# Kernel tuning notes

Hardware: AMD Instinct MI355X
Metric: run time of the kernel (lower is better)

Reference implementation:

```python
import math
import jax
import jax.numpy as jnp
from jax import lax

D_MODEL = 1024
BATCH = 32
SEQ = 2048
DEPTH = 2
DEC_BATCH = 16
DEC_SEQ = 64
PAST_LEN = 1024

CHUNK = 64
N_MIXERS = 2
N_ATTN_LAYERS = (DEPTH + 1) // 2
N_SSM_LAYERS = DEPTH // 2
N_HEADS = 16
N_KV_HEADS = 4
HEAD_DIM = D_MODEL // N_HEADS
Q_PER_KV = N_HEADS // N_KV_HEADS
QKV_DIM = (N_HEADS + 2 * N_KV_HEADS) * HEAD_DIM
ROT_DIM = HEAD_DIM // 4
ROPE_THETA = 500000.0
WINDOW = 128
BAND_CHUNKS = WINDOW // CHUNK
GROUP_SIZE = 16
N_GROUPS = D_MODEL // GROUP_SIZE
STATE_DIM = 64
D_FF = 2816
CONV_WIDTH = 3
NORM_EPS = 1e-6
NEG_INF = -1e30


def rms_norm(x, g):
    x32 = x.astype(jnp.float32)
    y = x32 * lax.rsqrt(jnp.mean(x32 * x32, axis=-1, keepdims=True) + NORM_EPS) * g.astype(jnp.float32)
    return y.astype(x.dtype)


def partial_rope(x, pos):
    half = ROT_DIM // 2
    inv_freq = jnp.power(jnp.float32(ROPE_THETA), -jnp.arange(half, dtype=jnp.float32) * (2.0 / ROT_DIM))
    ang = pos.astype(jnp.float32)[:, None] * inv_freq[None, :]
    cos = jnp.cos(ang)[None, :, None, :]
    sin = jnp.sin(ang)[None, :, None, :]
    xf = x.astype(jnp.float32)
    x1 = xf[..., :half]
    x2 = xf[..., half:ROT_DIM]
    out = jnp.concatenate([x1 * cos - x2 * sin, x2 * cos + x1 * sin, xf[..., ROT_DIM:]], axis=-1)
    return out.astype(x.dtype)


def qkv_project(h, w_qkv, b_qkv, pos):
    b, t, _ = h.shape
    qkv = h @ w_qkv + b_qkv
    nq = N_HEADS * HEAD_DIM
    nk = N_KV_HEADS * HEAD_DIM
    q = qkv[..., :nq].reshape(b, t, N_HEADS, HEAD_DIM)
    k = qkv[..., nq:nq + nk].reshape(b, t, N_KV_HEADS, HEAD_DIM)
    v = qkv[..., nq + nk:].reshape(b, t, N_KV_HEADS, HEAD_DIM)
    return partial_rope(q, pos), partial_rope(k, pos), v


def sink_softmax(s, sink, mask=None):
    if mask is not None:
        s = jnp.where(mask, s, NEG_INF)
    m = jnp.maximum(jnp.max(s, axis=-1, keepdims=True), sink)
    p = jnp.exp(s - m)
    return p / (jnp.sum(p, axis=-1, keepdims=True) + jnp.exp(sink - m))


def attn_prompt(h, w_qkv, b_qkv, sinks, w_o, b_o):
    b, s_len, _ = h.shape
    n_c = s_len // CHUNK
    q, k, v = qkv_project(h, w_qkv, b_qkv, jnp.arange(s_len))
    qb = q.reshape(b, n_c, CHUNK, N_KV_HEADS, Q_PER_KV, HEAD_DIM)
    pad = ((0, 0), (BAND_CHUNKS * CHUNK, 0), (0, 0), (0, 0))
    kp = jnp.pad(k, pad).reshape(b, n_c + BAND_CHUNKS, CHUNK, N_KV_HEADS, HEAD_DIM)
    vp = jnp.pad(v, pad).reshape(b, n_c + BAND_CHUNKS, CHUNK, N_KV_HEADS, HEAD_DIM)
    kb = jnp.concatenate([kp[:, j:j + n_c] for j in range(BAND_CHUNKS + 1)], axis=2)
    vb = jnp.concatenate([vp[:, j:j + n_c] for j in range(BAND_CHUNKS + 1)], axis=2)
    sc = jnp.einsum('bnqhgd,bnkhd->bnhgqk', qb, kb).astype(jnp.float32) * (HEAD_DIM ** -0.5)
    key_pos = (jnp.arange(n_c)[:, None] - BAND_CHUNKS) * CHUNK + jnp.arange((BAND_CHUNKS + 1) * CHUNK)[None, :]
    mask = (key_pos >= 0)[None, :, None, None, None, :]
    sink = sinks.astype(jnp.float32).reshape(N_KV_HEADS, Q_PER_KV)[None, None, :, :, None, None]
    p = sink_softmax(sc, sink, mask)
    o = jnp.einsum('bnhgqk,bnkhd->bnqhgd', p.astype(vb.dtype), vb).reshape(b, s_len, D_MODEL)
    return o @ w_o + b_o, k[:, -WINDOW:], v[:, -WINDOW:]


def attn_sample(h, ck, cv, w_qkv, b_qkv, sinks, w_o, b_o):
    b, t, _ = h.shape
    q, k, v = qkv_project(h, w_qkv, b_qkv, PAST_LEN + jnp.arange(t))
    kk = jnp.concatenate([ck.astype(k.dtype), k], axis=1)
    vv = jnp.concatenate([cv.astype(v.dtype), v], axis=1)
    qg = q.reshape(b, t, N_KV_HEADS, Q_PER_KV, HEAD_DIM)
    sc = jnp.einsum('bqhgd,bkhd->bhgqk', qg, kk).astype(jnp.float32) * (HEAD_DIM ** -0.5)
    sink = sinks.astype(jnp.float32).reshape(N_KV_HEADS, Q_PER_KV)[None, :, :, None, None]
    p = sink_softmax(sc, sink)
    o = jnp.einsum('bhgqk,bkhd->bqhgd', p.astype(vv.dtype), vv).reshape(b, t, D_MODEL)
    w_rows = ck.shape[1]
    return o @ w_o + b_o, kk[:, -w_rows:], vv[:, -w_rows:]


def _affine_combine(e1, e2):
    ar1, ai1, br1, bi1 = e1
    ar2, ai2, br2, bi2 = e2
    return (ar2 * ar1 - ai2 * ai1,
            ar2 * ai1 + ai2 * ar1,
            ar2 * br1 - ai2 * bi1 + br2,
            ar2 * bi1 + ai2 * br1 + bi2)


def s5_discretize(lam_re, lam_im, log_dt, b_re, b_im):
    lr = lam_re.astype(jnp.float32)
    li = lam_im.astype(jnp.float32)
    dt = jnp.exp(log_dt.astype(jnp.float32))[:, None]
    mag = jnp.exp(lr * dt)
    lbar_re = mag * jnp.cos(li * dt)
    lbar_im = mag * jnp.sin(li * dt)
    nr = lbar_re - 1.0
    ni = lbar_im
    den = lr * lr + li * li
    cr = (nr * lr + ni * li) / den
    ci = (ni * lr - nr * li) / den
    br = b_re.astype(jnp.float32)
    bi = b_im.astype(jnp.float32)
    bbar_re = cr[..., None] * br - ci[..., None] * bi
    bbar_im = cr[..., None] * bi + ci[..., None] * br
    return lbar_re, lbar_im, bbar_re, bbar_im


def s5_mixer(h, h0_re, h0_im, lam_re, lam_im, log_dt, b_re, b_im, c_re, c_im, d_skip, w_glu, b_glu):
    b, t, _ = h.shape
    blk = min(t, CHUNK)
    n_blk = t // blk
    u = h.astype(jnp.float32).reshape(b, n_blk, blk, N_GROUPS, GROUP_SIZE).transpose(1, 0, 2, 3, 4)
    lr, li, bbr, bbi = s5_discretize(lam_re, lam_im, log_dt, b_re, b_im)
    cr = c_re.astype(jnp.float32)
    ci = c_im.astype(jnp.float32)

    def block(carry, u_blk):
        hr, hi = carry
        xr = jnp.einsum('blgi,gpi->blgp', u_blk, bbr)
        xi = jnp.einsum('blgi,gpi->blgp', u_blk, bbi)
        xr = xr.at[:, 0].add(lr * hr - li * hi)
        xi = xi.at[:, 0].add(lr * hi + li * hr)
        ar = jnp.broadcast_to(lr, xr.shape)
        ai = jnp.broadcast_to(li, xi.shape)
        _, _, sr, si = lax.associative_scan(_affine_combine, (ar, ai, xr, xi), axis=1)
        y = jnp.einsum('blgp,gip->blgi', sr, cr) - jnp.einsum('blgp,gip->blgi', si, ci)
        return (sr[:, -1], si[:, -1]), y

    (hr, hi), ys = lax.scan(block, (h0_re.astype(jnp.float32), h0_im.astype(jnp.float32)), u)
    y = ys.transpose(1, 0, 2, 3, 4).reshape(b, t, D_MODEL) + d_skip.astype(jnp.float32) * h.astype(jnp.float32)
    z = jax.nn.gelu(y).astype(h.dtype)
    ag = z @ w_glu + b_glu
    out = ag[..., :D_MODEL] * jax.nn.sigmoid(ag[..., D_MODEL:])
    return out, hr, hi


def conv_ffn(h, prev, w_up, conv_w, conv_b, w_down):
    t = h.shape[1]
    up = h @ w_up
    full = jnp.concatenate([prev.astype(up.dtype), up], axis=1)
    c = conv_b
    for j in range(CONV_WIDTH):
        c = c + conv_w[j] * full[:, j:j + t]
    y = (jax.nn.gelu(c[..., :D_FF]) * c[..., D_FF:]) @ w_down
    return y, full[:, -(CONV_WIDTH - 1):]


def setup_inputs(seed: int = 0) -> dict:
    key = jax.random.key(seed)
    ks = iter(jax.random.split(key, 40))
    f32 = jnp.float32

    def nrm(shape, scale=1.0):
        return jax.random.normal(next(ks), shape, f32) * scale

    na, ns = N_ATTN_LAYERS, N_SSM_LAYERS
    win_rows = min(WINDOW, PAST_LEN)
    lam_im = jnp.pi * jnp.arange(STATE_DIM, dtype=f32)[None, None, :] + nrm((ns, N_GROUPS, STATE_DIM), 0.01)
    return {
        'x_prompt': nrm((BATCH, SEQ, D_MODEL)),
        'x_sample': nrm((DEC_BATCH, DEC_SEQ, D_MODEL)),
        'cache_k': nrm((na, DEC_BATCH, win_rows, N_KV_HEADS, HEAD_DIM)),
        'cache_v': nrm((na, DEC_BATCH, win_rows, N_KV_HEADS, HEAD_DIM)),
        'state_ssm_re': nrm((ns, DEC_BATCH, N_GROUPS, STATE_DIM), 0.5),
        'state_ssm_im': nrm((ns, DEC_BATCH, N_GROUPS, STATE_DIM), 0.5),
        'cache_conv': nrm((DEPTH, DEC_BATCH, CONV_WIDTH - 1, 2 * D_FF)),
        'g_pre_mix': 1.0 + nrm((DEPTH, D_MODEL), 0.05),
        'g_post_mix': 1.0 + nrm((DEPTH, D_MODEL), 0.05),
        'g_pre_ffn': 1.0 + nrm((DEPTH, D_MODEL), 0.05),
        'g_post_ffn': 1.0 + nrm((DEPTH, D_MODEL), 0.05),
        'w_qkv': nrm((na, D_MODEL, QKV_DIM), D_MODEL ** -0.5),
        'b_qkv': nrm((na, QKV_DIM), 0.02),
        'attn_sinks': nrm((na, N_HEADS), 0.5),
        'w_o': nrm((na, D_MODEL, D_MODEL), D_MODEL ** -0.5),
        'b_o': nrm((na, D_MODEL), 0.02),
        'ssm_lam_re': -0.5 + nrm((ns, N_GROUPS, STATE_DIM), 0.01),
        'ssm_lam_im': lam_im,
        'ssm_log_dt': jax.random.uniform(next(ks), (ns, N_GROUPS), f32, math.log(1e-3), math.log(1e-1)),
        'ssm_b_re': nrm((ns, N_GROUPS, STATE_DIM, GROUP_SIZE), (2 * GROUP_SIZE) ** -0.5),
        'ssm_b_im': nrm((ns, N_GROUPS, STATE_DIM, GROUP_SIZE), (2 * GROUP_SIZE) ** -0.5),
        'ssm_c_re': nrm((ns, N_GROUPS, GROUP_SIZE, STATE_DIM), (2 * STATE_DIM) ** -0.5),
        'ssm_c_im': nrm((ns, N_GROUPS, GROUP_SIZE, STATE_DIM), (2 * STATE_DIM) ** -0.5),
        'ssm_d': nrm((ns, D_MODEL)),
        'w_glu': nrm((ns, D_MODEL, 2 * D_MODEL), D_MODEL ** -0.5),
        'b_glu': nrm((ns, 2 * D_MODEL), 0.02),
        'w_up': nrm((DEPTH, D_MODEL, 2 * D_FF), D_MODEL ** -0.5),
        'conv_w': nrm((DEPTH, CONV_WIDTH, 2 * D_FF), CONV_WIDTH ** -0.5),
        'conv_b': nrm((DEPTH, 2 * D_FF), 0.02),
        'w_down': nrm((DEPTH, D_FF, D_MODEL), D_FF ** -0.5),
    }


def reference(x_prompt, x_sample, cache_k, cache_v, state_ssm_re, state_ssm_im, cache_conv,
              g_pre_mix, g_post_mix, g_pre_ffn, g_post_ffn,
              w_qkv, b_qkv, attn_sinks, w_o, b_o,
              ssm_lam_re, ssm_lam_im, ssm_log_dt, ssm_b_re, ssm_b_im, ssm_c_re, ssm_c_im, ssm_d, w_glu, b_glu,
              w_up, conv_w, conv_b, w_down):
    xp, xs = x_prompt, x_sample
    bp = xp.shape[0]
    k_p, v_p, k_s, v_s = [], [], [], []
    re_p, im_p, re_s, im_s = [], [], [], []
    conv_p, conv_s = [], []
    for i in range(DEPTH):
        j = i // N_MIXERS
        hp = rms_norm(xp, g_pre_mix[i])
        hs = rms_norm(xs, g_pre_mix[i])
        if i % N_MIXERS == 0:
            mp, kpi, vpi = attn_prompt(hp, w_qkv[j], b_qkv[j], attn_sinks[j], w_o[j], b_o[j])
            ms, ksi, vsi = attn_sample(hs, cache_k[j], cache_v[j], w_qkv[j], b_qkv[j], attn_sinks[j], w_o[j], b_o[j])
            k_p.append(kpi)
            v_p.append(vpi)
            k_s.append(ksi)
            v_s.append(vsi)
        else:
            ssm_params = (ssm_lam_re[j], ssm_lam_im[j], ssm_log_dt[j], ssm_b_re[j], ssm_b_im[j],
                          ssm_c_re[j], ssm_c_im[j], ssm_d[j], w_glu[j], b_glu[j])
            h0 = jnp.zeros((bp, N_GROUPS, STATE_DIM), jnp.float32)
            mp, hrp, hip = s5_mixer(hp, h0, h0, *ssm_params)
            ms, hrs, his = s5_mixer(hs, state_ssm_re[j], state_ssm_im[j], *ssm_params)
            re_p.append(hrp)
            im_p.append(hip)
            re_s.append(hrs)
# ... rest of the reference not shown
```

## Files before the change

kernel.hip:

```cpp
#include <hip/hip_runtime.h>
#include <hip/hip_cooperative_groups.h>
#include <cstdio>
#include <cstdint>
namespace cg = cooperative_groups;

#define LAS __attribute__((address_space(3)))
typedef unsigned short bf16_t;
typedef short bf16x8 __attribute__((ext_vector_type(8)));
typedef short s16x4 __attribute__((ext_vector_type(4)));
typedef float f32x4 __attribute__((ext_vector_type(4)));
typedef float f32x16 __attribute__((ext_vector_type(16)));
typedef unsigned u32x4 __attribute__((ext_vector_type(4)));
typedef unsigned u32x2 __attribute__((ext_vector_type(2)));

constexpr int DM = 1024, NB = 32, SEQ = 2048, MP = NB * SEQ, DB = 16, DS = 64, MS = DB * DS, MT = MP + MS;
constexpr int QKVD = 1536, FF = 2816, FF2 = 5632, NSEG = MT / 64;
constexpr int KVROWS = MP + DB * 192;
constexpr float EPS = 1e-6f, LOG2E = 1.4426950408889634f, QSCALE = 0.125f * 1.4426950408889634f;
constexpr size_t O_Y = 0, O_KP = (size_t)MT * DM, O_VP = O_KP + (size_t)NB * 128 * 256, O_KS = O_VP + (size_t)NB * 128 * 256, O_VS = O_KS + (size_t)DB * 128 * 256,
                 O_REP = O_VS + (size_t)DB * 128 * 256, O_IMP = O_REP + NB * 4096, O_RES = O_IMP + NB * 4096, O_IMS = O_RES + DB * 4096,
                 O_CP = O_IMS + DB * 4096, O_CS = O_CP + (size_t)2 * NB * 2 * FF2, O_END = O_CS + (size_t)2 * DB * 2 * FF2;
constexpr size_t MiB = 1u << 20;
constexpr size_t WS_WQKV = 1 * MiB, WS_WO = 4 * MiB, WS_WGLU = 6 * MiB, WS_WUP = 10 * MiB, WS_WDN = 32 * MiB, WS_ROPE = 43 * MiB, WS_SS = 44 * MiB,
                 WS_A = 54 * MiB, WS_MB = 185 * MiB, WS_E = 316 * MiB, WS_G = 406 * MiB, WS_Q = WS_G, WS_K = WS_G + 132 * MiB, WS_V = WS_K + 34 * MiB, WS_X16 = WS_G + 358 * MiB, WS_END = WS_X16 + 131 * MiB;
static_assert(WS_WUP + (size_t)2 * FF2 * DM * 2 <= WS_WDN && WS_WDN + (size_t)2 * DM * FF * 2 <= WS_ROPE && WS_SS + (size_t)MT * 32 * 4 <= WS_A, "ws map 1");
static_assert(WS_A + (size_t)MT * DM * 2 <= WS_MB && WS_MB + (size_t)MT * DM * 2 <= WS_E && WS_E + (size_t)NSEG * 4 * FF2 * 4 <= WS_G, "ws map 2");
static_assert(WS_X16 + (size_t)MT * DM * 2 <= WS_END, "ws map 4");
static_assert(WS_Q + (size_t)MT * DM * 2 <= WS_K && WS_K + (size_t)KVROWS * 256 * 2 <= WS_V && WS_V + (size_t)KVROWS * 256 * 2 <= WS_END && WS_G + (size_t)MT * FF * 2 <= WS_END, "ws map 3");

__device__ __forceinline__ unsigned cvt_pk_bf16(float lo, float hi) { unsigned r; asm volatile("v_cvt_pk_bf16_f32 %0, %1, %2" : "=v"(r) : "v"(lo), "v"(hi)); return r; }
__device__ __forceinline__ float bf2f(unsigned short b) { return __uint_as_float((unsigned)b << 16); }
__device__ __forceinline__ float gelu_tanh(float x) {
    const float x2 = x * x, u = x * (0.7978845608f + 0.0356774081f * x2);
    const float e = __builtin_amdgcn_exp2f(-2.885390082f * u);
    return x * __builtin_amdgcn_rcpf(1.0f + e);
}
__device__ __forceinline__ float sigmoid_f(float v) { return __builtin_amdgcn_rcpf(1.0f + __builtin_amdgcn_exp2f(-LOG2E * v)); }
__device__ __forceinline__ float wave_sum(float v) {
#pragma unroll
    for (int o = 1; o < 64; o <<= 1) v += __shfl_xor(v, o);
    return v;
}
template <int CTRL> __device__ __forceinline__ float dpp_f(float x) { return __builtin_bit_cast(float, __builtin_amdgcn_update_dpp(0, __builtin_bit_cast(int, x), CTRL, 0xf, 0xf, false)); }

namespace pg8 {
constexpr int BM = 256, BK = 64, HALF = 128, HTB = HALF * BK * 2, STAGE_BYTES = 8 * HTB, NXCD = 8, WGM = 8;
__host__ __device__ __forceinline__ int lds_byte(int r, int c) { const int st = (r >> 4) * 2 + (c >> 5), rr = r & 15, cc = c & 31, ob = rr * 64 + cc * 2; return st * 1024 + (ob ^ (((ob >> 9) & 1) << 5)); }
__host__ __device__ __forceinline__ void stage_rc(int b, int& R, int& C) { const int st = b / 1024, sb = b % 1024, swz = sb ^ (((sb >> 9) & 1) << 5); R = (st >> 1) * 16 + swz / 64; C = (st & 1) * 32 + (swz % 64) / 2; }
__host__ __device__ __forceinline__ int perm32(int rho) { const int n = rho >> 4, i = rho & 15; return 8 * (i >> 2) + 4 * n + (i & 3); }
struct Unit { int pm, pn; };
struct Gemm { const bf16_t* A; const bf16_t* Bt; int M, N, K; };
struct StaticOrder {
    int nM, nN, nwg, G, c;
    __device__ void init(int M, int N, int G_, int c_) { nM = M / BM; nN = N / BM; nwg = nM * nN; G = G_; c = c_; }
    __device__ bool next(int i, Unit& u) const {
        const long L = (long)i * G + c; if (L >= nwg) return false;
        int wgid = (int)L; { const int q = nwg / NXCD, r = nwg % NXCD, xcd = wgid % NXCD, off = wgid / NXCD; wgid = (xcd < r ? xcd * (q + 1) : r * (q + 1) + (xcd - r) * q) + off; }
        const int nig = WGM * nN, gid = wgid / nig, fm = gid * WGM, gsz = (nM - fm) < WGM ? (nM - fm) : WGM;
        u.pm = fm + ((wgid % nig) % gsz); u.pn = (wgid % nig) / gsz; return true;
    }
};
template <class Epi, bool ALIGN_EPI, bool SP2>
__device__ __forceinline__ void gemm_phase(LAS unsigned char* lds, const Gemm g, const StaticOrder& S, const Epi& E) {
    const int tid = threadIdx.x, wid = __builtin_amdgcn_readfirstlane(tid >> 6), lane = tid & 63, wr = wid >> 2, wc = wid & 3, fr = lane & 15, fq = lane >> 4;
    const int K = g.K, nt = K / BK;
    unsigned voffA[2], voffB[2];
#pragma unroll
    for (int i = 0; i < 2; ++i) { int R, C; stage_rc(tid * 16 + i * 8192, R, C); const int Rb = Epi::PERM ? ((R & ~31) + perm32(R & 31)) : R;
        voffA[i] = (unsigned)(R * K + C) * 2u; voffB[i] = (unsigned)(Rb * K + C) * 2u; }
    const size_t kstep = (size_t)(BK * 2);
    const size_t hstep = (size_t)HALF * K * 2;
    const size_t tstep = 2 * hstep;
    const unsigned ldsw = (unsigned)wid * 1024u;
    const int aoff = lds_byte(wr * 64 + fr, fq * 8), boff = lds_byte(wc * 32 + fr, fq * 8);
#define PG8_SA(b, h) (((b) * 2 + (h)) * HTB)
#define PG8_SB(b, h) ((4 + (b) * 2 + (h)) * HTB)
#define PG8_STAGE(bufoff, gbase, voff) do { _Pragma("unroll") for (int _i = 0; _i < 2; ++_i) \
        __builtin_amdgcn_global_load_lds((const unsigned*)((const char*)(gbase) + (voff)[_i]), (LAS unsigned*)(lds + (bufoff) + ldsw + _i * 8192), 16, 0, 0); } while (0)
#define PG8_LDA(dst, b, h) do { _Pragma("unroll") for (int m = 0; m < 4; ++m) _Pragma("unroll") for (int k = 0; k < 2; ++k) dst[m][k] = *(const LAS bf16x8*)(lds + PG8_SA(b, h) + aoff + m * 2048 + k * 1024); } while (0)
#define PG8_LDB(dst, b, h) do { _Pragma("unroll") for (int n = 0; n < 2; ++n) _Pragma("unroll") for (int k = 0; k < 2; ++k) dst[n][k] = *(const LAS bf16x8*)(lds + PG8_SB(b, h) + boff + n * 2048 + k * 1024); } while (0)
// ... 3 lines not shown
#define PG8_WAIT_L(n) asm volatile("s_waitcnt lgkmcnt(" #n ")" ::: "memory")
#define PG8_BAR __builtin_amdgcn_s_barrier()
#define PG8_SCHED __builtin_amdgcn_sched_barrier(0)
    Unit cur, nxt; int ui = 0;
    if (!S.next(0, cur)) return;
    f32x4 acc[2][2][4][2];
#pragma unroll
    for (int a = 0; a < 2; ++a)
#pragma unroll
        for (int b = 0; b < 2; ++b)
#pragma unroll
            for (int m = 0; m < 4; ++m)
#pragma unroll
                for (int n = 0; n < 2; ++n) acc[a][b][m][n] = (f32x4){0.f, 0.f, 0.f, 0.f};
    bf16x8 At[4][2], B0[2][2], B1[2][2];
    const char* cA = (const char*)g.A + (size_t)cur.pm * tstep; const char* cB = (const char*)g.Bt + (size_t)cur.pn * tstep;
    if constexpr (SP2) {
        PG8_STAGE(PG8_SB(0, 0), cB, voffB); PG8_STAGE(PG8_SB(0, 1), cB + hstep, voffB); PG8_STAGE(PG8_SA(0, 0), cA, voffA); PG8_STAGE(PG8_SA(0, 1), cA + hstep, voffA);
        if (wr == 1) PG8_BAR;
        PG8_WAIT_V(2); PG8_BAR;
        PG8_STAGE(PG8_SB(1, 0), cB + kstep, voffB); PG8_STAGE(PG8_SA(1, 0), cA + kstep, voffA); PG8_STAGE(PG8_SB(1, 1), cB + hstep + kstep, voffB);
        PG8_WAIT_V(6); PG8_BAR;
    } else {
        PG8_STAGE(PG8_SB(0, 0), cB, voffB); PG8_STAGE(PG8_SA(0, 0), cA, voffA); PG8_STAGE(PG8_SB(0, 1), cB + hstep, voffB); PG8_STAGE(PG8_SA(0, 1), cA + hstep, voffA);
        if (wr == 1) PG8_BAR;
        PG8_WAIT_V(4); PG8_BAR;
        PG8_STAGE(PG8_SB(1, 0), cB + kstep, voffB); PG8_STAGE(PG8_SA(1, 0), cA + kstep, voffA); PG8_STAGE(PG8_SB(1, 1), cB + hstep + kstep, voffB);
        PG8_WAIT_V(6); PG8_BAR;
    }
    for (;;) {
        const bool has_next = S.next(ui + 1, nxt);
        const char* nA = has_next ? (const char*)g.A + (size_t)nxt.pm * tstep : cA; const char* nB = has_next ? (const char*)g.Bt + (size_t)nxt.pn * tstep : cB;
        for (int t = 0; t < nt; t += 2) {
            const bool last = (t == nt - 2);
            const char* a1 = cA + (size_t)(t + 1) * kstep;
            const char* a2 = last ? nA : cA + (size_t)(t + 2) * kstep; const char* b2 = last ? nB : cB + (size_t)(t + 2) * kstep;
            const char* a3 = a2 + kstep; const char* b3 = b2 + kstep;
            if constexpr (SP2) {
            PG8_LDB(B0, 0, 0); PG8_LDB(B1, 0, 1); PG8_SCHED; PG8_LDA(At, 0, 0); PG8_STAGE(PG8_SA(1, 1), a1 + hstep, voffA);
            PG8_WAIT_V(8); PG8_WAIT_L(0); PG8_BAR; PG8_MMA(0, 0, At, B0); PG8_MMA(0, 1, At, B1); PG8_BAR; PG8_SCHED;
            PG8_LDA(At, 0, 1); PG8_STAGE(PG8_SB(0, 0), b2, voffB); PG8_STAGE(PG8_SB(0, 1), b2 + hstep, voffB); PG8_STAGE(PG8_SA(0, 0), a2, voffA);
            PG8_WAIT_V(8); PG8_WAIT_L(0); PG8_BAR; PG8_MMA(1, 0, At, B0); PG8_MMA(1, 1, At, B1); PG8_BAR; PG8_SCHED;
            PG8_LDB(B0, 1, 0); PG8_LDB(B1, 1, 1); PG8_SCHED; PG8_LDA(At, 1, 0); PG8_STAGE(PG8_SA(0, 1), a2 + hstep, voffA);
            PG8_WAIT_V(8); PG8_WAIT_L(0); PG8_BAR; PG8_MMA(0, 0, At, B0); PG8_MMA(0, 1, At, B1); PG8_BAR; PG8_SCHED;
            PG8_LDA(At, 1, 1); PG8_STAGE(PG8_SB(1, 0), b3, voffB); PG8_STAGE(PG8_SB(1, 1), b3 + hstep, voffB); PG8_STAGE(PG8_SA(1, 0), a3, voffA);
            PG8_WAIT_V(8); PG8_WAIT_L(0); PG8_BAR; PG8_MMA(1, 0, At, B0); PG8_MMA(1, 1, At, B1); PG8_BAR; PG8_SCHED;
            } else {
// ... 85 lines not shown
                        const int col = bj * 128 + lc0;
                        const size_t krow = prompt ? (size_t)r : (size_t)MP + b * 192 + 128 + t;
                        u32x4 w; w.x = cvt_pk_bf16(v[0][0], v[0][1]); w.y = cvt_pk_bf16(v[0][2], v[0][3]); w.z = cvt_pk_bf16(v[1][0], v[1][1]); w.w = cvt_pk_bf16(v[1][2], v[1][3]);
                        *(u32x4*)((kind == 1 ? Kb : Vb) + krow * 256 + col) = w;
                        float* o = nullptr;
                        if (prompt) { if (t >= SEQ - 128) o = (kind == 1 ? kp : vp) + ((size_t)(b * 128 + t - (SEQ - 128)) * 256 + col); }
                        else o = (kind == 1 ? ks : vs) + ((size_t)(b * 128 + 64 + t) * 256 + col);
                        if (o) { *(f32x4*)o = v[0]; *(f32x4*)(o + 4) = v[1]; }
                    }
                }
            }
    }
};
struct EpiPlainSS {
    static constexpr bool PERM = true;
    bf16_t* O; const float* bias; float* ss;
    __device__ __forceinline__ void operator()(const f32x4 (&acc)[2][2][4][2], const Unit& u, int wr, int wc, int fr, int fq) const {
        const int col0 = u.pn * 256 + wc * 32 + 8 * fq;
        f32x4 bv[2][2];
#pragma unroll
        for (int bj = 0; bj < 2; ++bj)
#pragma unroll
            for (int n = 0; n < 2; ++n) bv[bj][n] = bias ? *(const f32x4*)(bias + col0 + bj * 128 + 4 * n) : (f32x4){0.f, 0.f, 0.f, 0.f};
#pragma unroll
        for (int ai = 0; ai < 2; ++ai)
#pragma unroll
            for (int m = 0; m < 4; ++m) {
                const int r = u.pm * 256 + ai * 128 + wr * 64 + m * 16 + fr; float s = 0.f;
#pragma unroll
                for (int bj = 0; bj < 2; ++bj) {
                    const f32x4 v0 = acc[ai][bj][m][0] + bv[bj][0], v1 = acc[ai][bj][m][1] + bv[bj][1];
                    s += (v0[0] * v0[0] + v0[1] * v0[1]) + (v0[2] * v0[2] + v0[3] * v0[3]) + (v1[0] * v1[0] + v1[1] * v1[1]) + (v1[2] * v1[2] + v1[3] * v1[3]);
                    u32x4 w; w.x = cvt_pk_bf16(v0[0], v0[1]); w.y = cvt_pk_bf16(v0[2], v0[3]); w.z = cvt_pk_bf16(v1[0], v1[1]); w.w = cvt_pk_bf16(v1[2], v1[3]);
// ... 99 lines not shown
__device__ __forceinline__ void transpose_item(const float* W, int K, int N, bf16_t* WT, int pair_half, LAS float* scr, int item, int lane) {
    const int nblk = N / 32, kb = item / nblk, nb = item % nblk, k0 = 64 * kb, n0 = 32 * nb;
#pragma unroll 8
    for (int i = 0; i < 32; ++i) { const int kk = 2 * i + (lane >> 5); scr[kk * 33 + (lane & 31)] = W[(size_t)(k0 + kk) * N + n0 + (lane & 31)]; }
    asm volatile("s_waitcnt lgkmcnt(0)" ::: "memory");
    int r0 = n0;
    if (pair_half > 0) { const int half = n0 / pair_half, c = n0 % pair_half; r0 = 256 * (c / 128) + 128 * half + (c % 128); }
    const int c = lane & 7;
#pragma unroll
    for (int j = 0; j < 4; ++j) { const int n = (lane >> 3) + 8 * j; const LAS float* s = scr + (8 * c) * 33 + n;
        u32x4 o; o.x = pk2(s[0 * 33], s[1 * 33]); o.y = pk2(s[2 * 33], s[3 * 33]); o.z = pk2(s[4 * 33], s[5 * 33]); o.w = pk2(s[6 * 33], s[7 * 33]);
        *(u32x4*)(WT + (size_t)(r0 + n) * K + k0 + 8 * c) = o; }
    asm volatile("s_waitcnt lgkmcnt(0)" ::: "memory");
}

template <bool HAS_M, bool HAS_NEXT, bool XIN_F32, bool XOUT_F32>
__device__ __forceinline__ void row_pass(const void* xin, void* xout, const bf16_t* mrow, const float* ssrow, int nslots, const float* gpost, const float* gnext, bf16_t* arow, int lane) {
    f32x4 v[4];
#pragma unroll
    for (int j = 0; j < 4; ++j) {
        if constexpr (XIN_F32) v[j] = *((const f32x4*)xin + lane + 64 * j);
        else { const u32x2 xw = *((const u32x2*)xin + lane + 64 * j); v[j][0] = __uint_as_float(xw.x << 16); v[j][1] = __uint_as_float(xw.x & 0xffff0000u); v[j][2] = __uint_as_float(xw.y << 16); v[j][3] = __uint_as_float(xw.y & 0xffff0000u); }
    }
    if constexpr (HAS_M) {
        float s = (lane < nslots) ? ssrow[lane] : 0.f; s = wave_sum(s);
        const float rstd = 1.0f / sqrtf(s * (1.0f / DM) + EPS);
#pragma unroll
        for (int j = 0; j < 4; ++j) {
            const u32x2 mw = *((const u32x2*)mrow + lane + 64 * j); const f32x4 gp = *((const f32x4*)gpost + lane + 64 * j);
            v[j][0] += __uint_as_float(mw.x << 16) * rstd * gp[0]; v[j][1] += __uint_as_float(mw.x & 0xffff0000u) * rstd * gp[1];
            v[j][2] += __uint_as_float(mw.y << 16) * rstd * gp[2]; v[j][3] += __uint_as_float(mw.y & 0xffff0000u) * rstd * gp[3];
            if constexpr (XOUT_F32) *((f32x4*)xout + lane + 64 * j) = v[j];
            else { u32x2 w; w.x = cvt_pk_bf16(v[j][0], v[j][1]); w.y = cvt_pk_bf16(v[j][2], v[j][3]); *((u32x2*)xout + lane + 64 * j) = w; }
        }
    }
    if constexpr (HAS_NEXT) {
        float s2 = 0.f;
#pragma unroll
        for (int j = 0; j < 4; ++j) s2 += (v[j][0] * v[j][0] + v[j][1] * v[j][1]) + (v[j][2] * v[j][2] + v[j][3] * v[j][3]);
        s2 = wave_sum(s2);
        const float rstd2 = 1.0f / sqrtf(s2 * (1.0f / DM) + EPS);
#pragma unroll
        for (int j = 0; j < 4; ++j) { const f32x4 gn = *((const f32x4*)gnext + lane + 64 * j);
            u32x2 w; w.x = cvt_pk_bf16(v[j][0] * rstd2 * gn[0], v[j][1] * rstd2 * gn[1]); w.y = cvt_pk_bf16(v[j][2] * rstd2 * gn[2], v[j][3] * rstd2 * gn[3]);
            *((u32x2*)arow + lane + 64 * j) = w; }
    }
// ... 270 lines not shown
    }
    for (int i = blk * 512 + tid; i < SEQ * 8; i += G * 512) { const int pos = i >> 3, f = i & 7; const float inv_freq = powf(500000.0f, -(float)f * 0.125f); const float ang = (float)pos * inv_freq;
        rope[pos * 16 + f] = cosf(ang); rope[pos * 16 + 8 + f] = sinf(ang); }
    for (int i = blk * 512 + tid; i < DB * 128 * 64; i += G * 512) {
        const int b = i / (128 * 64), rem = i % (128 * 64), row = rem >> 6, c4 = (rem & 63) * 4;
        const f32x4 kv = *(const f32x4*)(args.in[2] + ((size_t)(b * 128 + row)) * 256 + c4), vv = *(const f32x4*)(args.in[3] + ((size_t)(b * 128 + row)) * 256 + c4);
        u32x2 kw, vw; kw.x = cvt_pk_bf16(kv[0], kv[1]); kw.y = cvt_pk_bf16(kv[2], kv[3]); vw.x = cvt_pk_bf16(vv[0], vv[1]); vw.y = cvt_pk_bf16(vv[2], vv[3]);
        const size_t krow = (size_t)MP + b * 192 + row;
        *(u32x2*)(Kbuf + krow * 256 + c4) = kw; *(u32x2*)(Vbuf + krow * 256 + c4) = vw;
        if (row >= 64) { *(f32x4*)(out + O_KS + ((size_t)(b * 128 + row - 64)) * 256 + c4) = kv; *(f32x4*)(out + O_VS + ((size_t)(b * 128 + row - 64)) * 256 + c4) = vv; }
    }
    for (int m = gw; m < MT; m += NGW) { const float* xr = (m < MP) ? args.in[0] + (size_t)m * DM : args.in[1] + (size_t)(m - MP) * DM;
        row_pass<false, true, true, true>(xr, nullptr, nullptr, nullptr, 0, nullptr, args.in[7], Abuf + (size_t)m * DM, lane); }
}
template <int MODE>
__device__ __forceinline__ void phase_rows(const float* x_prompt, const float* x_sample, bf16_t* X16, float* out, const bf16_t* Mbuf, const float* ss, int nslots, const float* gpost, const float* gnext, bf16_t* Abuf, int gw, int NGW, int lane) {
    for (int m = gw; m < MT; m += NGW) {
        if constexpr (MODE == 0) { const float* xr = (m < MP) ? x_prompt + (size_t)m * DM : x_sample + (size_t)(m - MP) * DM;
            row_pass<true, true, true, false>(xr, X16 + (size_t)m * DM, Mbuf + (size_t)m * DM, ss + (size_t)m * 32, nslots, gpost, gnext, Abuf + (size_t)m * DM, lane); }
        else if constexpr (MODE == 1) row_pass<true, true, false, false>(X16 + (size_t)m * DM, X16 + (size_t)m * DM, Mbuf + (size_t)m * DM, ss + (size_t)m * 32, nslots, gpost, gnext, Abuf + (size_t)m * DM, lane);
        else row_pass<true, false, false, true>(X16 + (size_t)m * DM, out + (size_t)m * DM, Mbuf + (size_t)m * DM, ss + (size_t)m * 32, nslots, gpost, nullptr, nullptr, lane);
    }
}
__device__ __forceinline__ void phase_up(LAS unsigned char* lds, const bf16_t* Abuf, const bf16_t* Wup_l, bf16_t* Gbuf, float* Ebuf, const float* cw, const float* cb, int G, int blk) {
    pg8::Gemm g{Abuf, Wup_l, MT, FF2, DM}; pg8::StaticOrder S; S.init(MT, FF2, G, blk);
    pg8::EpiUp E{Gbuf, Ebuf, cw, cb};
    pg8::gemm_phase<pg8::EpiUp, true, true>(lds, g, S, E);
}
__device__ __forceinline__ void phase_down(LAS unsigned char* lds, const bf16_t* Gbuf, const bf16_t* Wdn_l, bf16_t* Mbuf, float* ss, int G, int blk) {
    pg8::Gemm g{Gbuf, Wdn_l, MT, DM, FF}; pg8::StaticOrder S; S.init(MT, DM, G, blk);
    pg8::EpiPlainSS E{Mbuf, nullptr, ss};
    pg8::gemm_phase<pg8::EpiPlainSS, true, true>(lds, g, S, E);
}
__device__ __forceinline__ void phase_fix(const float* Ebuf, bf16_t* Gbuf, const float* cw, const float* cb, const float* cc, float* out, int l, int G, int blk, int tid) {
    for (int i = blk * 512 + tid; i < NSEG * 2 * (FF / 4); i += G * 512) {
        const int ri = i / (FF / 4), c4 = (i % (FF / 4)) * 4, seg = ri >> 1, j = ri & 1;
        f32x4 o;
        f32x4 cres[2];
#pragma unroll
        for (int hf = 0; hf < 2; ++hf) {
            const int col = hf * FF + c4;
            const f32x4 cur0 = *(const f32x4*)(Ebuf + ((size_t)seg * 4 + 0) * FF2 + col), cur1 = *(const f32x4*)(Ebuf + ((size_t)seg * 4 + 1) * FF2 + col);
            f32x4 p0 = {0.f, 0.f, 0.f, 0.f}, p1 = {0.f, 0.f, 0.f, 0.f};
            if (seg >= MP / 64) { const int b = seg - MP / 64; p0 = *(const f32x4*)(cc + ((size_t)b * 2 + 0) * FF2 + col); p1 = *(const f32x4*)(cc + ((size_t)b * 2 + 1) * FF2 + col); }
            else if ((seg & 31) != 0) { p0 = *(const f32x4*)(Ebuf + ((size_t)(seg - 1) * 4 + 2) * FF2 + col); p1 = *(const f32x4*)(Ebuf + ((size_t)(seg - 1) * 4 + 3) * FF2 + col); }
            const f32x4 w0 = *(const f32x4*)(cw + col), w1 = *(const f32x4*)(cw + FF2 + col), w2 = *(const f32x4*)(cw + 2 * FF2 + col), bb = *(const f32x4*)(cb + col);
// ... 12 lines not shown
        *(f32x4*)o = v;
    }
}

__global__ void __launch_bounds__(512, 2) fwd_kernel(Args args) {
    extern __shared__ __attribute__((aligned(16))) unsigned char lds_raw[];
    LAS unsigned char* lds = (LAS unsigned char*)lds_raw;
    const int tid = threadIdx.x, lane = tid & 63, wave = __builtin_amdgcn_readfirstlane(tid >> 6);
    const int G = gridDim.x, blk = blockIdx.x;
    const int gw = blk * 8 + wave, NGW = G * 8;
    unsigned char* ws = args.ws; float* out = args.out;
    const float* x_prompt = args.in[0]; const float* x_sample = args.in[1];
    bf16_t* Wqkv = (bf16_t*)(ws + WS_WQKV); bf16_t* Wo = (bf16_t*)(ws + WS_WO); bf16_t* Wglu = (bf16_t*)(ws + WS_WGLU); bf16_t* Wup = (bf16_t*)(ws + WS_WUP); bf16_t* Wdn = (bf16_t*)(ws + WS_WDN);
    float* rope = (float*)(ws + WS_ROPE); float* ss = (float*)(ws + WS_SS);
    bf16_t* Abuf = (bf16_t*)(ws + WS_A); bf16_t* Mbuf = (bf16_t*)(ws + WS_MB); float* Ebuf = (float*)(ws + WS_E); bf16_t* Gbuf = (bf16_t*)(ws + WS_G);
    bf16_t* X16 = (bf16_t*)(ws + WS_X16);
    bf16_t* Qbuf = (bf16_t*)(ws + WS_Q); bf16_t* Kbuf = (bf16_t*)(ws + WS_K); bf16_t* Vbuf = (bf16_t*)(ws + WS_V);


    const int lo = args.ph_lo, hi_ = args.ph_hi;
    volatile LAS unsigned* misc = (volatile LAS unsigned*)(lds + 131072 + 1024);
    if (tid < 2) misc[tid] = 0u;
    __syncthreads();
    XcdBarrier xbar; xbar.bar = (unsigned*)ws; xbar.x = 0; xbar.st = nullptr;
    if (args.coop) xbar = xcd_barrier_post((unsigned*)ws, misc);
    if (args.coop == 2) cg::this_grid().sync();
#define IN(k) (lo <= (k) && (k) < hi_)
#define SEAM(k) do { if (args.coop && (k) + 1 < hi_) xcd_barrier(xbar); } while (0)
#define REP(k) _Pragma("unroll") for (int rep_ = 0; rep_ <= ((PROBE_REPMASK >> (k)) & 1); ++rep_)
    if (IN(0)) { REP(0) { phase_prologue(lds, args, ws, out, G, blk, wave, lane, tid); } SEAM(0); }
    if (IN(1)) { REP(1) {
        pg8::Gemm g{Abuf, Wqkv, MT, QKVD, DM}; pg8::StaticOrder S; S.init(MT, QKVD, G, blk);
        pg8::EpiQKV E{Qbuf, Kbuf, Vbuf, args.in[12], rope, out + O_KP, out + O_VP, out + O_KS, out + O_VS};
        pg8::gemm_phase<pg8::EpiQKV, true, true>(lds, g, S, E); } SEAM(1); }
    if (IN(2)) { REP(2) { attn_phase(lds, Qbuf, Kbuf, Vbuf, Abuf, args.in[13], G, blk); } SEAM(2); }
    if (IN(3)) { REP(3) {
        pg8::Gemm g{Abuf, Wo, MT, DM, DM}; pg8::StaticOrder S; S.init(MT, DM, G, blk);
        pg8::EpiPlainSS E{Mbuf, args.in[15], ss};
        pg8::gemm_phase<pg8::EpiPlainSS, true, true>(lds, g, S, E); } SEAM(3); }
    if (IN(4)) { REP(4) { phase_rows<0>(x_prompt, x_sample, X16, out, Mbuf, ss, 16, args.in[8], args.in[9], Abuf, gw, NGW, lane); } SEAM(4); }
    if (IN(5)) { REP(5) { phase_up(lds, Abuf, Wup, Gbuf, Ebuf, args.in[27], args.in[28], G, blk); } SEAM(5); }
    if (IN(6)) { REP(6) { phase_fix(Ebuf, Gbuf, args.in[27], args.in[28], args.in[6], out, 0, G, blk, tid); } SEAM(6); }
    if (IN(7)) { REP(7) { phase_down(lds, Gbuf, Wdn, Mbuf, ss, G, blk); } SEAM(7); }
    if (IN(8)) { REP(8) { phase_rows<1>(x_prompt, x_sample, X16, out, Mbuf, ss, 16, args.in[10], args.in[7] + DM, Abuf, gw, NGW, lane); } SEAM(8); }
    if (IN(9)) { REP(9) {
        SsmP P{args.in[16], args.in[17], args.in[18], args.in[19], args.in[20], args.in[21], args.in[22], args.in[23], args.in[4], args.in[5], out + O_REP, out + O_IMP, out + O_RES, out + O_IMS};
        ssm_phase(lds, Abuf, Qbuf, P, G, blk); } SEAM(9); }
    if (IN(10)) { REP(10) {
        pg8::Gemm g{Qbuf, Wglu, MT, 2 * DM, DM}; pg8::StaticOrder S; S.init(MT, 2 * DM, G, blk);
        pg8::EpiGlu E{Mbuf, args.in[25], ss};
        pg8::gemm_phase<pg8::EpiGlu, true, true>(lds, g, S, E); } SEAM(10); }
    if (IN(11)) { REP(11) { phase_rows<1>(x_prompt, x_sample, X16, out, Mbuf, ss, 32, args.in[8] + DM, args.in[9] + DM, Abuf, gw, NGW, lane); } SEAM(11); }
    if (IN(12)) { REP(12) { phase_up(lds, Abuf, Wup + (size_t)FF2 * DM, Gbuf, Ebuf, args.in[27] + (size_t)3 * FF2, args.in[28] + FF2, G, blk); } SEAM(12); }
    if (IN(13)) { REP(13) { phase_fix(Ebuf, Gbuf, args.in[27] + (size_t)3 * FF2, args.in[28] + FF2, args.in[6] + (size_t)DB * 2 * FF2, out, 1, G, blk, tid); } SEAM(13); }
    if (IN(14)) { REP(14) { phase_down(lds, Gbuf, Wdn + (size_t)DM * FF, Mbuf, ss, G, blk); } SEAM(14); }
    if (IN(15)) { REP(15) { phase_rows<2>(x_prompt, x_sample, X16, out, Mbuf, ss, 16, args.in[10] + DM, nullptr, nullptr, gw, NGW, lane); } }
#undef IN
#undef SEAM
#undef REP
}

extern "C" void kernel_launch(void* const* d_in, const int* in_sizes, int n_in, void* d_out, int out_size, void* d_ws, size_t ws_size, hipStream_t stream) {
    static int grid = 0;
    if (grid == 0) {
        if (n_in != 30 || (size_t)out_size != O_END || ws_size < WS_END) { fprintf(stderr, "kernel_launch: unexpected shapes: n_in %d out %d ws %zu (need out %zu ws %zu)\n", n_in, out_size, ws_size, (size_t)O_END, (size_t)WS_END); grid = -1; return; }
        int dev = 0, cus = 0, per_cu = 0;
        hipGetDevice(&dev); hipDeviceGetAttribute(&cus, hipDeviceAttributeMultiprocessorCount, dev);
        if (hipFuncSetAttribute((const void*)fwd_kernel, hipFuncAttributeMaxDynamicSharedMemorySize, LDS_BYTES) != hipSuccess) { fprintf(stderr, "kernel_launch: hipFuncSetAttribute failed\n"); grid = -1; return; }
        if (hipOccupancyMaxActiveBlocksPerMultiprocessor(&per_cu, (const void*)fwd_kernel, 512, LDS_BYTES) != hipSuccess || per_cu < 1) { fprintf(stderr, "kernel_launch: occupancy query says %d\n", per_cu); per_cu = 1; }
        (void)hipGetLastError();
        grid = cus * 1;
// ... 16 lines not shown
```

Before: 4.181 ms.

## Split-K the sample-row tail tiles of N=1024 GEMMs with fp32 partial reduction

For the Wo and FFN-down GEMMs (N=1024), the output tiles covering the decode-sample rows are split along K into several slices (4 for Wo, 11 for down). Each slice writes fp32 partials to a new workspace buffer, and the following row-norm pass sums them and adds the bias. This is meant to fill the idle units at the end of the persistent GEMM tile schedule with finer-grained work. In exchange it adds extra fp32 traffic and reduction work for those rows, and it grows the workspace.

Result: faster. 4.025 ms (-3.7%).

```diff
diff --git a/kernel.hip b/kernel.hip
--- a/kernel.hip
+++ b/kernel.hip
@@ -22,7 +22,7 @@
                  O_CP = O_IMS + DB * 4096, O_CS = O_CP + (size_t)2 * NB * 2 * FF2, O_END = O_CS + (size_t)2 * DB * 2 * FF2;
 constexpr size_t MiB = 1u << 20;
 constexpr size_t WS_WQKV = 1 * MiB, WS_WO = 4 * MiB, WS_WGLU = 6 * MiB, WS_WUP = 10 * MiB, WS_WDN = 32 * MiB, WS_ROPE = 43 * MiB, WS_SS = 44 * MiB,
-                 WS_A = 54 * MiB, WS_MB = 185 * MiB, WS_E = 316 * MiB, WS_G = 406 * MiB, WS_Q = WS_G, WS_K = WS_G + 132 * MiB, WS_V = WS_K + 34 * MiB, WS_X16 = WS_G + 358 * MiB, WS_END = WS_X16 + 131 * MiB;
+                 WS_A = 54 * MiB, WS_MB = 185 * MiB, WS_E = 316 * MiB, WS_G = 406 * MiB, WS_Q = WS_G, WS_K = WS_G + 132 * MiB, WS_V = WS_K + 34 * MiB, WS_X16 = WS_G + 358 * MiB, WS_SACC = WS_X16 + 131 * MiB, WS_END = WS_SACC + 44 * MiB;
 static_assert(WS_WUP + (size_t)2 * FF2 * DM * 2 <= WS_WDN && WS_WDN + (size_t)2 * DM * FF * 2 <= WS_ROPE && WS_SS + (size_t)MT * 32 * 4 <= WS_A, "ws map 1");
 static_assert(WS_A + (size_t)MT * DM * 2 <= WS_MB && WS_MB + (size_t)MT * DM * 2 <= WS_E && WS_E + (size_t)NSEG * 4 * FF2 * 4 <= WS_G, "ws map 2");
 static_assert(WS_X16 + (size_t)MT * DM * 2 <= WS_END, "ws map 4");
@@ -48,22 +48,27 @@
 __host__ __device__ __forceinline__ int lds_byte(int r, int c) { const int st = (r >> 4) * 2 + (c >> 5), rr = r & 15, cc = c & 31, ob = rr * 64 + cc * 2; return st * 1024 + (ob ^ (((ob >> 9) & 1) << 5)); }
 __host__ __device__ __forceinline__ void stage_rc(int b, int& R, int& C) { const int st = b / 1024, sb = b % 1024, swz = sb ^ (((sb >> 9) & 1) << 5); R = (st >> 1) * 16 + swz / 64; C = (st & 1) * 32 + (swz % 64) / 2; }
 __host__ __device__ __forceinline__ int perm32(int rho) { const int n = rho >> 4, i = rho & 15; return 8 * (i >> 2) + 4 * n + (i & 3); }
-struct Unit { int pm, pn; };
+struct Unit { int pm, pn, kt0, nkt; };
 struct Gemm { const bf16_t* A; const bf16_t* Bt; int M, N, K; };
 struct StaticOrder {
-    int nM, nN, nwg, G, c;
-    __device__ void init(int M, int N, int G_, int c_) { nM = M / BM; nN = N / BM; nwg = nM * nN; G = G_; c = c_; }
-    __device__ bool next(int i, Unit& u) const {
+    int nM, nN, nwg, G, c, nMf, ns, ktiles, nfull;
+    __device__ void init(int M, int N, int K, int G_, int c_, int nMf_ = -1, int ns_ = 1) { nM = M / BM; nN = N / BM; G = G_; c = c_; ktiles = K / BK; nMf = nMf_ < 0 ? nM : nMf_; ns = ns_; nfull = nMf * nN; nwg = nfull + (nM - nMf) * nN * ns; }
+    __device__ __forceinline__ bool next(int i, Unit& u) const {
         const long L = (long)i * G + c; if (L >= nwg) return false;
-        int wgid = (int)L; { const int q = nwg / NXCD, r = nwg % NXCD, xcd = wgid % NXCD, off = wgid / NXCD; wgid = (xcd < r ? xcd * (q + 1) : r * (q + 1) + (xcd - r) * q) + off; }
-        const int nig = WGM * nN, gid = wgid / nig, fm = gid * WGM, gsz = (nM - fm) < WGM ? (nM - fm) : WGM;
-        u.pm = fm + ((wgid % nig) % gsz); u.pn = (wgid % nig) / gsz; return true;
+        int pm, pn, kt0 = 0, nkt = ktiles;
+        if (L >= nfull) { const int s = (int)L - nfull, tile = s / ns, sl = s - tile * ns; pm = nMf + tile / nN; pn = tile % nN; nkt = ktiles / ns; kt0 = sl * nkt; }
+        else {
+            int wgid = (int)L; { const int q = nfull / NXCD, r = nfull % NXCD, xcd = wgid % NXCD, off = wgid / NXCD; wgid = (xcd < r ? xcd * (q + 1) : r * (q + 1) + (xcd - r) * q) + off; }
+            const int nig = WGM * nN, gid = wgid / nig, fm = gid * WGM, gsz = (nMf - fm) < WGM ? (nMf - fm) : WGM;
+            pm = fm + ((wgid % nig) % gsz); pn = (wgid % nig) / gsz;
+        }
+        u = Unit{pm, pn, kt0, nkt}; return true;
     }
 };
 template <class Epi, bool ALIGN_EPI, bool SP2>
 __device__ __forceinline__ void gemm_phase(LAS unsigned char* lds, const Gemm g, const StaticOrder& S, const Epi& E) {
     const int tid = threadIdx.x, wid = __builtin_amdgcn_readfirstlane(tid >> 6), lane = tid & 63, wr = wid >> 2, wc = wid & 3, fr = lane & 15, fq = lane >> 4;
-    const int K = g.K, nt = K / BK;
+    const int K = g.K;
     unsigned voffA[2], voffB[2];
 #pragma unroll
     for (int i = 0; i < 2; ++i) { int R, C; stage_rc(tid * 16 + i * 8192, R, C); const int Rb = Epi::PERM ? ((R & ~31) + perm32(R & 31)) : R;
@@ -97,7 +102,7 @@
 #pragma unroll
                 for (int n = 0; n < 2; ++n) acc[a][b][m][n] = (f32x4){0.f, 0.f, 0.f, 0.f};
     bf16x8 At[4][2], B0[2][2], B1[2][2];
-    const char* cA = (const char*)g.A + (size_t)cur.pm * tstep; const char* cB = (const char*)g.Bt + (size_t)cur.pn * tstep;
+    const char* cA = (const char*)g.A + (size_t)cur.pm * tstep + (size_t)cur.kt0 * kstep; const char* cB = (const char*)g.Bt + (size_t)cur.pn * tstep + (size_t)cur.kt0 * kstep;
     if constexpr (SP2) {
         PG8_STAGE(PG8_SB(0, 0), cB, voffB); PG8_STAGE(PG8_SB(0, 1), cB + hstep, voffB); PG8_STAGE(PG8_SA(0, 0), cA, voffA); PG8_STAGE(PG8_SA(0, 1), cA + hstep, voffA);
         if (wr == 1) PG8_BAR;
@@ -113,7 +118,8 @@
     }
     for (;;) {
         const bool has_next = S.next(ui + 1, nxt);
-        const char* nA = has_next ? (const char*)g.A + (size_t)nxt.pm * tstep : cA; const char* nB = has_next ? (const char*)g.Bt + (size_t)nxt.pn * tstep : cB;
+        const char* nA = has_next ? (const char*)g.A + (size_t)nxt.pm * tstep + (size_t)nxt.kt0 * kstep : cA; const char* nB = has_next ? (const char*)g.Bt + (size_t)nxt.pn * tstep + (size_t)nxt.kt0 * kstep : cB;
+        const int nt = cur.nkt;
         for (int t = 0; t < nt; t += 2) {
             const bool last = (t == nt - 2);
             const char* a1 = cA + (size_t)(t + 1) * kstep;
@@ -229,9 +235,21 @@
 };
 struct EpiPlainSS {
     static constexpr bool PERM = true;
-    bf16_t* O; const float* bias; float* ss;
+    bf16_t* O; const float* bias; float* ss; float* sacc; int ktiles;
     __device__ __forceinline__ void operator()(const f32x4 (&acc)[2][2][4][2], const Unit& u, int wr, int wc, int fr, int fq) const {
         const int col0 = u.pn * 256 + wc * 32 + 8 * fq;
+        if (u.nkt != ktiles) {
+            const int slice = u.kt0 / u.nkt;
+#pragma unroll
+            for (int ai = 0; ai < 2; ++ai)
+#pragma unroll
+                for (int m = 0; m < 4; ++m) {
+                    const int r = u.pm * 256 + ai * 128 + wr * 64 + m * 16 + fr - MP; float* sp = sacc + ((size_t)slice * MS + r) * DM + col0;
+#pragma unroll
+                    for (int bj = 0; bj < 2; ++bj) { *(f32x4*)(sp + bj * 128) = acc[ai][bj][m][0]; *(f32x4*)(sp + bj * 128 + 4) = acc[ai][bj][m][1]; }
+                }
+            return;
+        }
         f32x4 bv[2][2];
 #pragma unroll
         for (int bj = 0; bj < 2; ++bj)
@@ -361,8 +379,8 @@
     asm volatile("s_waitcnt lgkmcnt(0)" ::: "memory");
 }
 
-template <bool HAS_M, bool HAS_NEXT, bool XIN_F32, bool XOUT_F32>
-__device__ __forceinline__ void row_pass(const void* xin, void* xout, const bf16_t* mrow, const float* ssrow, int nslots, const float* gpost, const float* gnext, bf16_t* arow, int lane) {
+template <bool HAS_M, bool HAS_NEXT, bool XIN_F32, bool XOUT_F32, bool M_F32 = false>
+__device__ __forceinline__ void row_pass(const void* xin, void* xout, const bf16_t* mrow, const float* ssrow, int nslots, const float* gpost, const float* gnext, bf16_t* arow, int lane, const float* saccrow = nullptr, const float* mbias = nullptr) {
     f32x4 v[4];
 #pragma unroll
     for (int j = 0; j < 4; ++j) {
@@ -370,13 +388,25 @@
         else { const u32x2 xw = *((const u32x2*)xin + lane + 64 * j); v[j][0] = __uint_as_float(xw.x << 16); v[j][1] = __uint_as_float(xw.x & 0xffff0000u); v[j][2] = __uint_as_float(xw.y << 16); v[j][3] = __uint_as_float(xw.y & 0xffff0000u); }
     }
     if constexpr (HAS_M) {
-        float s = (lane < nslots) ? ssrow[lane] : 0.f; s = wave_sum(s);
+        f32x4 mv[4]; float s;
+        if constexpr (M_F32) {
+            s = 0.f;
+#pragma unroll
+            for (int j = 0; j < 4; ++j) { mv[j] = mbias ? *((const f32x4*)mbias + lane + 64 * j) : (f32x4){0.f, 0.f, 0.f, 0.f};
+                for (int sl = 0; sl < nslots; ++sl) mv[j] += *((const f32x4*)(saccrow + (size_t)sl * MS * DM) + lane + 64 * j);
+                s += (mv[j][0] * mv[j][0] + mv[j][1] * mv[j][1]) + (mv[j][2] * mv[j][2] + mv[j][3] * mv[j][3]); }
+        } else {
+            s = (lane < nslots) ? ssrow[lane] : 0.f;
+#pragma unroll
+            for (int j = 0; j < 4; ++j) { const u32x2 mw = *((const u32x2*)mrow + lane + 64 * j);
+                mv[j][0] = __uint_as_float(mw.x << 16); mv[j][1] = __uint_as_float(mw.x & 0xffff0000u); mv[j][2] = __uint_as_float(mw.y << 16); mv[j][3] = __uint_as_float(mw.y & 0xffff0000u); }
+        }
+        s = wave_sum(s);
         const float rstd = 1.0f / sqrtf(s * (1.0f / DM) + EPS);
 #pragma unroll
         for (int j = 0; j < 4; ++j) {
-            const u32x2 mw = *((const u32x2*)mrow + lane + 64 * j); const f32x4 gp = *((const f32x4*)gpost + lane + 64 * j);
-            v[j][0] += __uint_as_float(mw.x << 16) * rstd * gp[0]; v[j][1] += __uint_as_float(mw.x & 0xffff0000u) * rstd * gp[1];
-            v[j][2] += __uint_as_float(mw.y << 16) * rstd * gp[2]; v[j][3] += __uint_as_float(mw.y & 0xffff0000u) * rstd * gp[3];
+            const f32x4 gp = *((const f32x4*)gpost + lane + 64 * j);
+            v[j] += mv[j] * rstd * gp;
             if constexpr (XOUT_F32) *((f32x4*)xout + lane + 64 * j) = v[j];
             else { u32x2 w; w.x = cvt_pk_bf16(v[j][0], v[j][1]); w.y = cvt_pk_bf16(v[j][2], v[j][3]); *((u32x2*)xout + lane + 64 * j) = w; }
         }
@@ -677,22 +707,28 @@
         row_pass<false, true, true, true>(xr, nullptr, nullptr, nullptr, 0, nullptr, args.in[7], Abuf + (size_t)m * DM, lane); }
 }
 template <int MODE>
-__device__ __forceinline__ void phase_rows(const float* x_prompt, const float* x_sample, bf16_t* X16, float* out, const bf16_t* Mbuf, const float* ss, int nslots, const float* gpost, const float* gnext, bf16_t* Abuf, int gw, int NGW, int lane) {
+__device__ __forceinline__ void phase_rows(const float* x_prompt, const float* x_sample, bf16_t* X16, float* out, const bf16_t* Mbuf, const float* ss, int nslots, const float* gpost, const float* gnext, bf16_t* Abuf, int gw, int NGW, int lane, const float* sacc, const float* mbias, int ns) {
     for (int m = gw; m < MT; m += NGW) {
+        const bool sp = (sacc != nullptr) && (m >= MP); const float* sr = sp ? sacc + (size_t)(m - MP) * DM : nullptr;
         if constexpr (MODE == 0) { const float* xr = (m < MP) ? x_prompt + (size_t)m * DM : x_sample + (size_t)(m - MP) * DM;
-            row_pass<true, true, true, false>(xr, X16 + (size_t)m * DM, Mbuf + (size_t)m * DM, ss + (size_t)m * 32, nslots, gpost, gnext, Abuf + (size_t)m * DM, lane); }
-        else if constexpr (MODE == 1) row_pass<true, true, false, false>(X16 + (size_t)m * DM, X16 + (size_t)m * DM, Mbuf + (size_t)m * DM, ss + (size_t)m * 32, nslots, gpost, gnext, Abuf + (size_t)m * DM, lane);
-        else row_pass<true, false, false, true>(X16 + (size_t)m * DM, out + (size_t)m * DM, Mbuf + (size_t)m * DM, ss + (size_t)m * 32, nslots, gpost, nullptr, nullptr, lane);
+            if (sp) row_pass<true, true, true, false, true>(xr, X16 + (size_t)m * DM, nullptr, nullptr, ns, gpost, gnext, Abuf + (size_t)m * DM, lane, sr, mbias);
+            else row_pass<true, true, true, false>(xr, X16 + (size_t)m * DM, Mbuf + (size_t)m * DM, ss + (size_t)m * 32, nslots, gpost, gnext, Abuf + (size_t)m * DM, lane); }
+        else if constexpr (MODE == 1) {
+            if (sp) row_pass<true, true, false, false, true>(X16 + (size_t)m * DM, X16 + (size_t)m * DM, nullptr, nullptr, ns, gpost, gnext, Abuf + (size_t)m * DM, lane, sr, mbias);
+            else row_pass<true, true, false, false>(X16 + (size_t)m * DM, X16 + (size_t)m * DM, Mbuf + (size_t)m * DM, ss + (size_t)m * 32, nslots, gpost, gnext, Abuf + (size_t)m * DM, lane); }
+        else {
+            if (sp) row_pass<true, false, false, true, true>(X16 + (size_t)m * DM, out + (size_t)m * DM, nullptr, nullptr, ns, gpost, nullptr, nullptr, lane, sr, mbias);
+            else row_pass<true, false, false, true>(X16 + (size_t)m * DM, out + (size_t)m * DM, Mbuf + (size_t)m * DM, ss + (size_t)m * 32, nslots, gpost, nullptr, nullptr, lane); }
     }
 }
 __device__ __forceinline__ void phase_up(LAS unsigned char* lds, const bf16_t* Abuf, const bf16_t* Wup_l, bf16_t* Gbuf, float* Ebuf, const float* cw, const float* cb, int G, int blk) {
-    pg8::Gemm g{Abuf, Wup_l, MT, FF2, DM}; pg8::StaticOrder S; S.init(MT, FF2, G, blk);
+    pg8::Gemm g{Abuf, Wup_l, MT, FF2, DM}; pg8::StaticOrder S; S.init(MT, FF2, DM, G, blk);
     pg8::EpiUp E{Gbuf, Ebuf, cw, cb};
     pg8::gemm_phase<pg8::EpiUp, true, true>(lds, g, S, E);
 }
-__device__ __forceinline__ void phase_down(LAS unsigned char* lds, const bf16_t* Gbuf, const bf16_t* Wdn_l, bf16_t* Mbuf, float* ss, int G, int blk) {
-    pg8::Gemm g{Gbuf, Wdn_l, MT, DM, FF}; pg8::StaticOrder S; S.init(MT, DM, G, blk);
-    pg8::EpiPlainSS E{Mbuf, nullptr, ss};
+__device__ __forceinline__ void phase_down(LAS unsigned char* lds, const bf16_t* Gbuf, const bf16_t* Wdn_l, bf16_t* Mbuf, float* ss, float* sacc, int G, int blk) {
+    pg8::Gemm g{Gbuf, Wdn_l, MT, DM, FF}; pg8::StaticOrder S; S.init(MT, DM, FF, G, blk, MP / 256, 11);
+    pg8::EpiPlainSS E{Mbuf, nullptr, ss, sacc, FF / 64};
     pg8::gemm_phase<pg8::EpiPlainSS, true, true>(lds, g, S, E);
 }
 __device__ __forceinline__ void phase_fix(const float* Ebuf, bf16_t* Gbuf, const float* cw, const float* cb, const float* cc, float* out, int l, int G, int blk, int tid) {
@@ -735,7 +771,7 @@
     bf16_t* Wqkv = (bf16_t*)(ws + WS_WQKV); bf16_t* Wo = (bf16_t*)(ws + WS_WO); bf16_t* Wglu = (bf16_t*)(ws + WS_WGLU); bf16_t* Wup = (bf16_t*)(ws + WS_WUP); bf16_t* Wdn = (bf16_t*)(ws + WS_WDN);
     float* rope = (float*)(ws + WS_ROPE); float* ss = (float*)(ws + WS_SS);
     bf16_t* Abuf = (bf16_t*)(ws + WS_A); bf16_t* Mbuf = (bf16_t*)(ws + WS_MB); float* Ebuf = (float*)(ws + WS_E); bf16_t* Gbuf = (bf16_t*)(ws + WS_G);
-    bf16_t* X16 = (bf16_t*)(ws + WS_X16);
+    bf16_t* X16 = (bf16_t*)(ws + WS_X16); float* sacc = (float*)(ws + WS_SACC);
     bf16_t* Qbuf = (bf16_t*)(ws + WS_Q); bf16_t* Kbuf = (bf16_t*)(ws + WS_K); bf16_t* Vbuf = (bf16_t*)(ws + WS_V);
 
 
@@ -751,31 +787,31 @@
 #define REP(k) _Pragma("unroll") for (int rep_ = 0; rep_ <= ((PROBE_REPMASK >> (k)) & 1); ++rep_)
     if (IN(0)) { REP(0) { phase_prologue(lds, args, ws, out, G, blk, wave, lane, tid); } SEAM(0); }
     if (IN(1)) { REP(1) {
-        pg8::Gemm g{Abuf, Wqkv, MT, QKVD, DM}; pg8::StaticOrder S; S.init(MT, QKVD, G, blk);
+        pg8::Gemm g{Abuf, Wqkv, MT, QKVD, DM}; pg8::StaticOrder S; S.init(MT, QKVD, DM, G, blk);
         pg8::EpiQKV E{Qbuf, Kbuf, Vbuf, args.in[12], rope, out + O_KP, out + O_VP, out + O_KS, out + O_VS};
         pg8::gemm_phase<pg8::EpiQKV, true, true>(lds, g, S, E); } SEAM(1); }
     if (IN(2)) { REP(2) { attn_phase(lds, Qbuf, Kbuf, Vbuf, Abuf, args.in[13], G, blk); } SEAM(2); }
     if (IN(3)) { REP(3) {
-        pg8::Gemm g{Abuf, Wo, MT, DM, DM}; pg8::StaticOrder S; S.init(MT, DM, G, blk);
-        pg8::EpiPlainSS E{Mbuf, args.in[15], ss};
+        pg8::Gemm g{Abuf, Wo, MT, DM, DM}; pg8::StaticOrder S; S.init(MT, DM, DM, G, blk, MP / 256, 4);
+        pg8::EpiPlainSS E{Mbuf, args.in[15], ss, sacc, DM / 64};
         pg8::gemm_phase<pg8::EpiPlainSS, true, true>(lds, g, S, E); } SEAM(3); }
-    if (IN(4)) { REP(4) { phase_rows<0>(x_prompt, x_sample, X16, out, Mbuf, ss, 16, args.in[8], args.in[9], Abuf, gw, NGW, lane); } SEAM(4); }
+    if (IN(4)) { REP(4) { phase_rows<0>(x_prompt, x_sample, X16, out, Mbuf, ss, 16, args.in[8], args.in[9], Abuf, gw, NGW, lane, sacc, args.in[15], 4); } SEAM(4); }
     if (IN(5)) { REP(5) { phase_up(lds, Abuf, Wup, Gbuf, Ebuf, args.in[27], args.in[28], G, blk); } SEAM(5); }
     if (IN(6)) { REP(6) { phase_fix(Ebuf, Gbuf, args.in[27], args.in[28], args.in[6], out, 0, G, blk, tid); } SEAM(6); }
-    if (IN(7)) { REP(7) { phase_down(lds, Gbuf, Wdn, Mbuf, ss, G, blk); } SEAM(7); }
-    if (IN(8)) { REP(8) { phase_rows<1>(x_prompt, x_sample, X16, out, Mbuf, ss, 16, args.in[10], args.in[7] + DM, Abuf, gw, NGW, lane); } SEAM(8); }
+    if (IN(7)) { REP(7) { phase_down(lds, Gbuf, Wdn, Mbuf, ss, sacc, G, blk); } SEAM(7); }
+    if (IN(8)) { REP(8) { phase_rows<1>(x_prompt, x_sample, X16, out, Mbuf, ss, 16, args.in[10], args.in[7] + DM, Abuf, gw, NGW, lane, sacc, nullptr, 11); } SEAM(8); }
     if (IN(9)) { REP(9) {
         SsmP P{args.in[16], args.in[17], args.in[18], args.in[19], args.in[20], args.in[21], args.in[22], args.in[23], args.in[4], args.in[5], out + O_REP, out + O_IMP, out + O_RES, out + O_IMS};
         ssm_phase(lds, Abuf, Qbuf, P, G, blk); } SEAM(9); }
     if (IN(10)) { REP(10) {
-        pg8::Gemm g{Qbuf, Wglu, MT, 2 * DM, DM}; pg8::StaticOrder S; S.init(MT, 2 * DM, G, blk);
+        pg8::Gemm g{Qbuf, Wglu, MT, 2 * DM, DM}; pg8::StaticOrder S; S.init(MT, 2 * DM, DM, G, blk);
         pg8::EpiGlu E{Mbuf, args.in[25], ss};
         pg8::gemm_phase<pg8::EpiGlu, true, true>(lds, g, S, E); } SEAM(10); }
-    if (IN(11)) { REP(11) { phase_rows<1>(x_prompt, x_sample, X16, out, Mbuf, ss, 32, args.in[8] + DM, args.in[9] + DM, Abuf, gw, NGW, lane); } SEAM(11); }
+    if (IN(11)) { REP(11) { phase_rows<1>(x_prompt, x_sample, X16, out, Mbuf, ss, 32, args.in[8] + DM, args.in[9] + DM, Abuf, gw, NGW, lane, nullptr, nullptr, 0); } SEAM(11); }
     if (IN(12)) { REP(12) { phase_up(lds, Abuf, Wup + (size_t)FF2 * DM, Gbuf, Ebuf, args.in[27] + (size_t)3 * FF2, args.in[28] + FF2, G, blk); } SEAM(12); }
     if (IN(13)) { REP(13) { phase_fix(Ebuf, Gbuf, args.in[27] + (size_t)3 * FF2, args.in[28] + FF2, args.in[6] + (size_t)DB * 2 * FF2, out, 1, G, blk, tid); } SEAM(13); }
-    if (IN(14)) { REP(14) { phase_down(lds, Gbuf, Wdn + (size_t)DM * FF, Mbuf, ss, G, blk); } SEAM(14); }
-    if (IN(15)) { REP(15) { phase_rows<2>(x_prompt, x_sample, X16, out, Mbuf, ss, 16, args.in[10] + DM, nullptr, nullptr, gw, NGW, lane); } }
+    if (IN(14)) { REP(14) { phase_down(lds, Gbuf, Wdn + (size_t)DM * FF, Mbuf, ss, sacc, G, blk); } SEAM(14); }
+    if (IN(15)) { REP(15) { phase_rows<2>(x_prompt, x_sample, X16, out, Mbuf, ss, 16, args.in[10] + DM, nullptr, nullptr, gw, NGW, lane, sacc, nullptr, 11); } }
 #undef IN
 #undef SEAM
 #undef REP
```
